# Optimization experiments

Measured on AMD Instinct MI355X. Metric: run time of the kernel, lower is better.

Reference implementation:

```python
"""Two-layer hybrid bidirectional encoder trunk (Hymba-style parallel head groups) applied to two request batches with shared weights.

Inputs: x_prompt (BATCH, SEQ, D_MODEL), x_sample (DEC_BATCH, DEC_SEQ, D_MODEL), plus per-layer weights stacked on a leading DEPTH axis.
Outputs: (y_prompt (BATCH, SEQ, D_MODEL), y_sample (DEC_BATCH, DEC_SEQ, D_MODEL)).
Each layer: x += W_out [A(h) | B(h) | C(h)], h = RMSNorm(x) W_in (columns partitioned among mixers);
            x += ConvGatedMLP(RMSNorm(x)).  Final RMSNorm.
  A: windowed GQA (+-128) with learned per-head sink logit, ALiBi, banded 128-blocks.
  B: differential attention (Diff-Transformer), dense bidirectional, ALiBi, 128-query blocks.
  C: LongNet dilated attention, 3 head groups with (window, dilation) = (128,1),(512,4),(2048,16),
     centred offsets, keys gathered by stride, groups combined by softmax denominators, ALiBi.
"""
import math
import jax, jax.numpy as jnp
from jax import lax
import numpy as np

D_MODEL = 1024
BATCH = 1
SEQ = 16384
DEPTH = 2
DEC_BATCH = 8
DEC_SEQ = 4096

HEAD_DIM = 64
BLOCK = 128
EPS = 1e-6
SUBLN_EPS = 1e-5
NEG = -1e30
A_HEADS = 4
A_KV_HEADS = 2
A_WINDOW = 128
B_HEADS = 4
B_VDIM = 2 * HEAD_DIM
C_PAIRS = ((128, 1), (512, 4), (2048, 16))
C_GROUPS = 3
C_HEADS = 4
C_REACH = 1024
D_FF = 2816
CONV_W = 3
A_Q = A_HEADS * HEAD_DIM
A_KV = A_KV_HEADS * HEAD_DIM
B_QK = B_HEADS * 2 * HEAD_DIM
B_V = B_HEADS * B_VDIM
C_QKV = C_GROUPS * C_HEADS * HEAD_DIM
D_IN = A_Q + 2 * A_KV + 2 * B_QK + B_V + 3 * C_QKV
D_MIX = A_Q + B_V + C_HEADS * HEAD_DIM


def rmsnorm(x, g, eps=EPS):
    xf = x.astype(jnp.float32)
    y = xf * lax.rsqrt(jnp.mean(xf * xf, axis=-1, keepdims=True) + eps)
    return (y * g.astype(jnp.float32)).astype(x.dtype)


def alibi_slopes(n):
    return jnp.asarray(2.0 ** (-8.0 * np.arange(1, n + 1) / n), dtype=jnp.float32)


def c_offsets():
    return jnp.asarray(np.stack([d * np.arange(-(w // (2 * d)), w // (2 * d) + 1) for (w, d) in C_PAIRS]), dtype=jnp.int32)


def window_gqa_sink(q, k, v, sink):
    B, S = q.shape[0], q.shape[1]
    nb = S // BLOCK
    g = A_HEADS // A_KV_HEADS
    scale = HEAD_DIM ** -0.5
    qb = q.astype(jnp.float32).reshape(B, nb, BLOCK, A_KV_HEADS, g, HEAD_DIM)
    pad = ((0, 0), (BLOCK, BLOCK), (0, 0), (0, 0))

    def band(t):
        tb = jnp.pad(t.astype(jnp.float32), pad).reshape(B, nb + 2, BLOCK, A_KV_HEADS, HEAD_DIM)
        return jnp.concatenate([tb[:, :-2], tb[:, 1:-1], tb[:, 2:]], axis=2)

    kb, vb = band(k), band(v)
    qi = jnp.arange(BLOCK)[:, None]
    kc = jnp.arange(3 * BLOCK)[None, :]
    dist = kc - BLOCK - qi
    s_pos = jnp.arange(nb)[:, None, None] * BLOCK + kc[None] - BLOCK
    valid = (jnp.abs(dist)[None] <= A_WINDOW) & (s_pos >= 0) & (s_pos < S)
    slopes = alibi_slopes(A_HEADS).reshape(A_KV_HEADS, g)
    logits = jnp.einsum('bnqhgd,bnkhd->bnhgqk', qb, kb) * scale
    logits = logits - slopes[:, :, None, None] * jnp.abs(dist).astype(jnp.float32)
    logits = jnp.where(valid[None, :, None, None], logits, NEG)
    sink_b = sink.astype(jnp.float32).reshape(A_KV_HEADS, g)[:, :, None, None]
    m = jnp.maximum(jnp.max(logits, axis=-1, keepdims=True), sink_b)
    p = jnp.exp(logits - m)
    den = jnp.sum(p, axis=-1, keepdims=True) + jnp.exp(sink_b - m)
    o = jnp.einsum('bnhgqk,bnkhd->bnqhgd', p / den, vb)
    return o.reshape(B, S, A_HEADS * HEAD_DIM).astype(q.dtype)


def diff_attention(q, k, v, lam, lam_init, subln_g):
    B, S = q.shape[0], q.shape[1]
    nb = S // BLOCK
    scale = HEAD_DIM ** -0.5
    slopes = alibi_slopes(B_HEADS)
    kf = k.astype(jnp.float32)
    vf = v.astype(jnp.float32)
    qb = jnp.moveaxis(q.astype(jnp.float32).reshape(B, nb, BLOCK, B_HEADS, 2, HEAD_DIM), 1, 0)
    kpos = jnp.arange(S)

    def one_block(args):
        qblk, i = args
        qpos = i * BLOCK + jnp.arange(BLOCK)
        logits = jnp.einsum('bqhmd,bkhmd->bhmqk', qblk, kf) * scale
        logits = logits - slopes[:, None, None, None] * jnp.abs(qpos[:, None] - kpos[None, :]).astype(jnp.float32)
        a = jax.nn.softmax(logits, axis=-1)
        w = a[:, :, 0] - lam * a[:, :, 1]
        return jnp.einsum('bhqk,bkhe->bqhe', w, vf)

    o = lax.map(one_block, (qb, jnp.arange(nb)))
    o = jnp.moveaxis(o, 0, 1).reshape(B, S, B_HEADS, B_VDIM)
    o = rmsnorm(o, subln_g, SUBLN_EPS) * (1.0 - lam_init)
    return o.reshape(B, S, B_HEADS * B_VDIM).astype(q.dtype)


def dilated_attention(q, k, v):
    B, S = q.shape[0], q.shape[1]
    nb = S // BLOCK
    scale = HEAD_DIM ** -0.5
    span = BLOCK + 2 * C_REACH
    offs = c_offsets()
    slopes = alibi_slopes(C_GROUPS * C_HEADS).reshape(C_GROUPS, C_HEADS)
    pad = ((0, 0), (C_REACH, C_REACH), (0, 0), (0, 0), (0, 0))
    kp = jnp.pad(k.astype(jnp.float32), pad)
    vp = jnp.pad(v.astype(jnp.float32), pad)
    qb = jnp.moveaxis(q.astype(jnp.float32).reshape(B, nb, BLOCK, C_GROUPS, C_HEADS, HEAD_DIM), 1, 0)
    loc = jnp.arange(BLOCK)[:, None, None] + C_REACH + offs[None]
    gidx = jnp.arange(C_GROUPS)[None, :, None]
    dpen = jnp.abs(offs).astype(jnp.float32)[:, None, :]

    def one_block(args):
        qblk, i = args
        ks = lax.dynamic_slice_in_dim(kp, i * BLOCK, span, axis=1)
        vs = lax.dynamic_slice_in_dim(vp, i * BLOCK, span, axis=1)
        kg = ks[:, loc, gidx]
        vg = vs[:, loc, gidx]
        spos = i * BLOCK + jnp.arange(BLOCK)[:, None, None] + offs[None]
        valid = (spos >= 0) & (spos < S)
        logits = jnp.einsum('bqghd,bqgjhd->bqghj', qblk, kg) * scale
        logits = logits - slopes[:, :, None] * dpen
        logits = jnp.where(valid[None, :, :, None, :], logits, NEG)
        lse = jax.nn.logsumexp(logits, axis=-1)
        og = jnp.einsum('bqghj,bqgjhd->bqghd', jnp.exp(logits - lse[..., None]), vg)
        wg = jax.nn.softmax(lse, axis=2)
        return jnp.einsum('bqgh,bqghd->bqhd', wg, og)

    o = lax.map(one_block, (qb, jnp.arange(nb)))
    return jnp.moveaxis(o, 0, 1).reshape(B, S, C_HEADS * HEAD_DIM).astype(q.dtype)


def conv_gated_mlp(h, w_up, conv_w, conv_b, w_down):
    u = h @ w_up
    up = jnp.pad(u, ((0, 0), (1, 1), (0, 0)))
    u = up[:, :-2] * conv_w[0] + up[:, 1:-1] * conv_w[1] + up[:, 2:] * conv_w[2] + conv_b
    gate, val = jnp.split(u, 2, axis=-1)
    return (jax.nn.silu(gate) * val) @ w_down


def trunk(x, ln1, w_in, a_sink, lam_q1, lam_k1, lam_q2, lam_k2, subln, w_out,
          ln2, w_up, conv_w, conv_b, w_down, ln_f):
    B, S = x.shape[0], x.shape[1]
    cuts = np.cumsum([A_Q, A_KV, A_KV, B_QK, B_QK, B_V, C_QKV, C_QKV])
    for l in range(DEPTH):
        h = rmsnorm(x, ln1[l])
        proj = h @ w_in[l]
        aq, ak, av, bq, bk, bv, cq, ck, cv = jnp.split(proj, [int(c) for c in cuts], axis=-1)
        o_a = window_gqa_sink(aq.reshape(B, S, A_HEADS, HEAD_DIM),
                              ak.reshape(B, S, A_KV_HEADS, HEAD_DIM),
                              av.reshape(B, S, A_KV_HEADS, HEAD_DIM), a_sink[l])
        lam_init = 0.8 - 0.6 * math.exp(-0.3 * l)
        lam = (jnp.exp(jnp.sum(lam_q1[l].astype(jnp.float32) * lam_k1[l].astype(jnp.float32)))
               - jnp.exp(jnp.sum(lam_q2[l].astype(jnp.float32) * lam_k2[l].astype(jnp.float32))) + lam_init)
        o_b = diff_attention(bq.reshape(B, S, B_HEADS, 2, HEAD_DIM),
                             bk.reshape(B, S, B_HEADS, 2, HEAD_DIM),
                             bv.reshape(B, S, B_HEADS, B_VDIM), lam, lam_init, subln[l])
        cshape = (B, S, C_GROUPS, C_HEADS, HEAD_DIM)
        o_c = dilated_attention(cq.reshape(cshape), ck.reshape(cshape), cv.reshape(cshape))
        x = x + jnp.concatenate([o_a, o_b, o_c], axis=-1) @ w_out[l]
        x = x + conv_gated_mlp(rmsnorm(x, ln2[l]), w_up[l], conv_w[l], conv_b[l], w_down[l])
    return rmsnorm(x, ln_f)


def setup_inputs(seed: int = 0) -> dict:
    key = jax.random.key(seed)
    ks = jax.random.split(key, 20)
    f32 = jnp.float32
    nrm = lambda k, s, sc: jax.random.normal(k, s, f32) * sc
    return {
        "x_prompt": nrm(ks[0], (BATCH, SEQ, D_MODEL), 1.0),
        "x_sample": nrm(ks[1], (DEC_BATCH, DEC_SEQ, D_MODEL), 1.0),
        "ln1": 1.0 + nrm(ks[2], (DEPTH, D_MODEL), 0.02),
        "w_in": nrm(ks[3], (DEPTH, D_MODEL, D_IN), D_MODEL ** -0.5),
        "a_sink": nrm(ks[4], (DEPTH, A_HEADS), 0.5),
        "lam_q1": nrm(ks[5], (DEPTH, HEAD_DIM), 0.1),
        "lam_k1": nrm(ks[6], (DEPTH, HEAD_DIM), 0.1),
        "lam_q2": nrm(ks[7], (DEPTH, HEAD_DIM), 0.1),
        "lam_k2": nrm(ks[8], (DEPTH, HEAD_DIM), 0.1),
        "subln": 1.0 + nrm(ks[9], (DEPTH, B_VDIM), 0.02),
        "w_out": nrm(ks[10], (DEPTH, D_MIX, D_MODEL), 0.5 * D_MIX ** -0.5),
        "ln2": 1.0 + nrm(ks[11], (DEPTH, D_MODEL), 0.02),
        "w_up": nrm(ks[12], (DEPTH, D_MODEL, 2 * D_FF), D_MODEL ** -0.5),
        "conv_w": nrm(ks[13], (DEPTH, CONV_W, 2 * D_FF), CONV_W ** -0.5),
        "conv_b": nrm(ks[14], (DEPTH, 2 * D_FF), 0.02),
        "w_down": nrm(ks[15], (DEPTH, D_FF, D_MODEL), 0.5 * D_FF ** -0.5),
        "ln_f": 1.0 + nrm(ks[16], (D_MODEL,), 0.02),
    }


def reference(x_prompt, x_sample, ln1, w_in, a_sink, lam_q1, lam_k1, lam_q2, lam_k2, subln,
              w_out, ln2, w_up, conv_w, conv_b, w_down, ln_f):
    y_prompt = trunk(x_prompt, ln1, w_in, a_sink, lam_q1, lam_k1, lam_q2, lam_k2, subln, w_out,
                     ln2, w_up, conv_w, conv_b, w_down, ln_f)
    y_sample = trunk(x_sample, ln1, w_in, a_sink, lam_q1, lam_k1, lam_q2, lam_k2, subln, w_out,
                     ln2, w_up, conv_w, conv_b, w_down, ln_f)
    return (y_prompt, y_sample)
```

## Files before the change

kernel.hip:

```cpp
#include <hip/hip_runtime.h>
#include <hip/hip_cooperative_groups.h>
#include <cstdio>
#include <cstdint>
#include <cmath>
namespace cg = cooperative_groups;
namespace pg8 {
#define PG8_LAS __attribute__((address_space(3)))
typedef unsigned short bf16_t;
typedef short bf16x8 __attribute__((ext_vector_type(8)));
typedef float f32x4 __attribute__((ext_vector_type(4)));
typedef unsigned u32x4 __attribute__((ext_vector_type(4)));
constexpr int BM = 256, BK = 64, HALF = 128, HTB = HALF * BK * 2  , STAGE_BYTES = 8 * HTB, NXCD = 8, WGM = 8;

__host__ __device__ __forceinline__ int lds_byte(int r, int c) { const int st = (r >> 4) * 2 + (c >> 5), rr = r & 15, cc = c & 31, ob = rr * 64 + cc * 2; return st * 1024 + (ob ^ (((ob >> 9) & 1) << 5)); }
__host__ __device__ __forceinline__ void stage_rc(int b, int& R, int& C) { const int st = b / 1024, sb = b % 1024, swz = sb ^ (((sb >> 9) & 1) << 5); R = (st >> 1) * 16 + swz / 64; C = (st & 1) * 32 + (swz % 64) / 2; }
__host__ __device__ __forceinline__ int perm32(int rho) { const int n = rho >> 4, i = rho & 15; return 8 * (i >> 2) + 4 * n + (i & 3); }

struct Unit { int pm, pn; };
struct Gemm { const bf16_t* A; const bf16_t* Bt; int M, N, K; int a_rows = 256; };

struct StaticOrder {
    int nM, nN, nwg, G, c;
    __host__ __device__ void init(int M, int N, int G_, int c_) { nM = M / BM; nN = N / BM; nwg = nM * nN; G = G_; c = c_; }
    __host__ __device__ bool next(int i, Unit& u) const {
// ... 289 lines not shown
#define XB_TOP      3328
#define XB_TOPGEN   3392
#define XCD_BAR_WORDS 3456
#define XB_SPIN_CAP (1u << 18)

__device__ __forceinline__ unsigned xb_ld(unsigned* p)              { return __hip_atomic_load(p, __ATOMIC_RELAXED, __HIP_MEMORY_SCOPE_AGENT); }
__device__ __forceinline__ unsigned xb_add(unsigned* p, unsigned v) { return __hip_atomic_fetch_add(p, v, __ATOMIC_RELAXED, __HIP_MEMORY_SCOPE_AGENT); }
__device__ __forceinline__ unsigned xb_xcc_id() { return (unsigned)__builtin_amdgcn_s_getreg((3 << 11) | 20) & 0xFu; }
#define XB_SPIN(cond, bar) do { unsigned _sp = 0; while (cond) { __builtin_amdgcn_s_sleep(1); \
    if ((++_sp & 255u) == 0u) { if (xb_ld(&(bar)[XB_TMO])) break; if (_sp > XB_SPIN_CAP) { atomicAdd(&(bar)[XB_TMO], 1u); break; } } } } while (0)

struct XcdBarrier {
    unsigned* bar; unsigned x;
    volatile LAS unsigned* st;
};

__device__ __forceinline__ XcdBarrier xcd_barrier_post(unsigned* bar, volatile LAS unsigned* st) {
    XcdBarrier b; b.bar = bar; b.x = xb_xcc_id(); b.st = st;
    if (threadIdx.x == 0) (void)xb_add(&bar[XB_XCNT(b.x)], 1u);
    return b;
}
__device__ __forceinline__ void xcd_barrier_complete(unsigned* bar, unsigned x, unsigned& nloc, unsigned& nx) {
    const unsigned G = gridDim.x * gridDim.y * gridDim.z;
    unsigned sum, cnt, mine, sp = 0u;
    for (;;) {
        sum = 0u; cnt = 0u; mine = 0u;
#pragma unroll
        for (unsigned j = 0; j < 16; ++j) { const unsigned c = xb_ld(&bar[XB_XCNT(j)]); sum += c; cnt += (c > 0u) ? 1u : 0u; mine = (j == x) ? c : mine; }
        if (sum == G) break;
        __builtin_amdgcn_s_sleep(1);
        if ((++sp & 255u) == 0u) { if (xb_ld(&bar[XB_TMO])) break; if (sp > XB_SPIN_CAP) { atomicAdd(&bar[XB_TMO], 1u); break; } }
    }
    nloc = mine > 0u ? mine : 1u; nx = cnt > 0u ? cnt : 1u;
}

__device__ __forceinline__ void xcd_barrier(const XcdBarrier& b) {
    asm volatile("s_waitcnt vmcnt(0)" ::: "memory");
    __syncthreads();
    if (threadIdx.x == 0) {
        unsigned* bar = b.bar;
        __builtin_amdgcn_s_waitcnt(0);
        unsigned nloc = b.st[0], nx = b.st[1];
        if (nloc == 0u) { xcd_barrier_complete(bar, b.x, nloc, nx); b.st[0] = nloc; b.st[1] = nx; }
        const unsigned old = xb_add(&bar[XB_XSUB(b.x)], 1u);
        const unsigned gen = old / nloc;
        if (old + 1u == (gen + 1u) * nloc) {
            __builtin_amdgcn_fence(__ATOMIC_RELEASE, "agent");
            asm volatile("s_waitcnt vmcnt(0)" ::: "memory");
            const unsigned og = xb_add(&bar[XB_TOP], 1u);
            const unsigned tg = og / nx;
            if (og + 1u == (tg + 1u) * nx) xb_add(&bar[XB_TOPGEN], 1u);
            else XB_SPIN(xb_ld(&bar[XB_TOPGEN]) == tg, bar);
            __builtin_amdgcn_fence(__ATOMIC_ACQUIRE, "agent");
            xb_add(&bar[XB_XGEN(b.x)], 1u);
            asm volatile("s_waitcnt vmcnt(0)" ::: "memory");
        } else {
            XB_SPIN(xb_ld(&bar[XB_XGEN(b.x)]) == gen, bar);
            __builtin_amdgcn_fence(__ATOMIC_ACQUIRE, "agent");
            asm volatile("s_waitcnt vmcnt(0)" ::: "memory");
        }
    }
    __syncthreads();
}
typedef unsigned short bf16_t;
typedef short bf16x8 __attribute__((ext_vector_type(8)));
typedef short s16x4 __attribute__((ext_vector_type(4)));
typedef float f32x16 __attribute__((ext_vector_type(16)));
typedef float f32x4 __attribute__((ext_vector_type(4)));
typedef float f32x2 __attribute__((ext_vector_type(2)));
typedef unsigned u32x4 __attribute__((ext_vector_type(4)));
typedef unsigned u32x2 __attribute__((ext_vector_type(2)));

constexpr int DM = 1024, DIN = 4352, DFF = 2816, DUP = 2 * DFF, DEPTH = 2;
constexpr int CH_ROWS = 16384, NCHUNK = 3;
constexpr int TW = 784;
constexpr int T_C = 0, T_L = 768;
constexpr float LOG2E = 1.4426950408889634f, LN2 = 0.6931471805599453f;
constexpr float QSCALE = 0.125f * LOG2E;
constexpr size_t MiB = 1u << 20;
constexpr size_t WS_WIN = 0, WS_WOUT = 18 * MiB, WS_WUP = 22 * MiB, WS_WDN = 44 * MiB, WS_HB = 56 * MiB, WS_PROJ = 88 * MiB, WS_TMP = 264 * MiB, WS_CTL = 394 * MiB, WS_XB = 395 * MiB, WS_SSQ = 459 * MiB, WS_END = 460 * MiB;
constexpr int LDS_BYTES = 147456 + 256 + 8192;
constexpr int NTHREADS = 512;

struct Args { const float* in[17]; float* out; unsigned char* ws; };

__device__ __forceinline__ float wave_sum(float v) {
#pragma unroll
    for (int o = 1; o < 64; o <<= 1) v += __shfl_xor(v, o);
    return v;
}
__device__ __forceinline__ unsigned f2bf(float f) { unsigned u = __builtin_bit_cast(unsigned, f); return (u + 0x7fffu + ((u >> 16) & 1u)) >> 16; }
__device__ __forceinline__ unsigned pk2(float lo, float hi) { return f2bf(lo) | (f2bf(hi) << 16); }
__device__ __forceinline__ float bf2f(unsigned short b) { return __builtin_bit_cast(float, (unsigned)b << 16); }

__device__ __forceinline__ void transpose_item(const float* W, int K, int N, bf16_t* WT, LAS float* scr, int item, int lane, const float* gain, bool gate_perm = false) {
    const int nblk = N / 32, kb = item / nblk, nb = item % nblk, k0 = 64 * kb, n0 = 32 * nb;
#pragma unroll 8
    for (int i = 0; i < 32; ++i) { const int kk = 2 * i + (lane >> 5); scr[kk * 33 + (lane & 31)] = W[(size_t)(k0 + kk) * N + n0 + (lane & 31)] * (gain ? gain[k0 + kk] : 1.f); }
    asm volatile("s_waitcnt lgkmcnt(0)" ::: "memory");
    const int c = lane & 7;
    const int half_ = N / 2, v_ = n0 >= half_ ? n0 - half_ : n0, d0 = gate_perm ? 256 * (v_ / 128) + (n0 >= half_ ? 128 : 0) + (v_ % 128) : n0;
#pragma unroll
    for (int j = 0; j < 4; ++j) { const int n = (lane >> 3) + 8 * j; const LAS float* s = scr + (8 * c) * 33 + n;
        u32x4 o; o.x = pk2(s[0 * 33], s[1 * 33]); o.y = pk2(s[2 * 33], s[3 * 33]); o.z = pk2(s[4 * 33], s[5 * 33]); o.w = pk2(s[6 * 33], s[7 * 33]);
        *(u32x4*)(WT + (size_t)(d0 + n) * K + k0 + 8 * c) = o; }
    asm volatile("s_waitcnt lgkmcnt(0)" ::: "memory");
}

__device__ __forceinline__ void rms_row_to_bf16(const float* xrow, const float* gain, bf16_t* orow, int lane) {
    const f32x4* xr = (const f32x4*)xrow + lane; const f32x4* gr = (const f32x4*)gain + lane;
    f32x4 v[4]; float s = 0.f;
#pragma unroll
    for (int j = 0; j < 4; ++j) { v[j] = xr[64 * j]; s += (v[j].x * v[j].x + v[j].y * v[j].y) + (v[j].z * v[j].z + v[j].w * v[j].w); }
    const float rstd = 1.f / sqrtf(wave_sum(s) * (1.f / DM) + 1e-6f);
    u32x2* o8 = (u32x2*)orow + lane;
#pragma unroll
    for (int j = 0; j < 4; ++j) { const f32x4 g = gr[64 * j]; u32x2 w; w.x = pk2(v[j].x * rstd * g.x, v[j].y * rstd * g.y); w.y = pk2(v[j].z * rstd * g.z, v[j].w * rstd * g.w); o8[64 * j] = w; }
}
__device__ __forceinline__ void rms_row_f32(float* xrow, const float* gain, int lane) {
    f32x4* xr = (f32x4*)xrow + lane; const f32x4* gr = (const f32x4*)gain + lane;
    f32x4 v[4]; float s = 0.f;
#pragma unroll
    for (int j = 0; j < 4; ++j) { v[j] = xr[64 * j]; s += (v[j].x * v[j].x + v[j].y * v[j].y) + (v[j].z * v[j].z + v[j].w * v[j].w); }
    const float rstd = 1.f / sqrtf(wave_sum(s) * (1.f / DM) + 1e-6f);
#pragma unroll
    for (int j = 0; j < 4; ++j) { const f32x4 g = gr[64 * j]; xr[64 * j] = v[j] * rstd * g; }
}

constexpr int KSTR = 144;
constexpr int ATT_K_OFF = 0, ATT_V_OFF = 2 * 64 * KSTR, ATT_SCR_OFF = ATT_V_OFF + 2 * 64 * 320;
__device__ __forceinline__ int crow(int r, int hi) { return (r & 3) + 8 * (r >> 2) + 4 * hi; }
typedef short v4i16_t __attribute__((ext_vector_type(4)));
__device__ __forceinline__ s16x4 vtr(const LAS unsigned char* p) { return __builtin_bit_cast(s16x4, __builtin_amdgcn_ds_read_tr16_b64_v4i16((LAS v4i16_t*)p)); }

template <int VD, bool WIN>
__device__ __forceinline__ void attn_unit(LAS unsigned char* lds, const bf16_t* Qp, const bf16_t* Kp, const bf16_t* Vp, size_t pitch,
                                          int q0, int L, float slope2, int W, float m_init, float l_init,
                                          float* Oout, size_t opitch, float* lse_out, size_t lpitch, bf16_t* Obf) {
    constexpr int VSTR = VD * 2 + 64, ND = VD / 32, VCH = VD / 8, VLD = 64 * VCH / NTHREADS;
    int tid_l = threadIdx.x; asm volatile("" : "+v"(tid_l)); const int tid = tid_l, lane = tid & 63, r32 = lane & 31, hi = lane >> 5, wid = __builtin_amdgcn_readfirstlane(tid >> 6);
    const int qw = q0 + wid * 32;
    int tlo = 0, thi = L / 64;
    if (WIN) { const int a = q0 - W; tlo = a > 0 ? a / 64 : 0; const int b = q0 + 256 + W; thi = (b < L ? b : L) / 64; }
    bf16x8 qr[4];
    { const bf16_t* qrow = Qp + (size_t)(qw + r32) * pitch + hi * 8;
#pragma unroll
      for (int d0 = 0; d0 < 4; ++d0) qr[d0] = *(const bf16x8*)(qrow + d0 * 16); }
    f32x16 o[ND];
#pragma unroll
    for (int d = 0; d < ND; ++d)
#pragma unroll
        for (int r = 0; r < 16; ++r) o[d][r] = 0.f;
    float m = m_init, l = hi == 0 ? l_init : 0.f;
    LAS float* wsf = (LAS float*)(lds + ATT_SCR_OFF) + wid * 64;
    const int krow = tid >> 3, kch = tid & 7;
    u32x4 kreg; u32x4 vreg[VLD];
#define ATT_GLOAD(t) do { kreg = *(const u32x4*)(Kp + (size_t)(64 * (t) + krow) * pitch + kch * 8); \
        _Pragma("unroll") for (int i_ = 0; i_ < VLD; ++i_) { const int idx_ = tid + NTHREADS * i_; vreg[i_] = *(const u32x4*)(Vp + (size_t)(64 * (t) + idx_ / VCH) * pitch + (idx_ % VCH) * 8); } } while (0)
#define ATT_LSTORE(b) do { *(LAS u32x4*)(lds + ATT_K_OFF + (b) * 64 * KSTR + krow * KSTR + kch * 16) = kreg; \
        _Pragma("unroll") for (int i_ = 0; i_ < VLD; ++i_) { const int idx_ = tid + NTHREADS * i_; *(LAS u32x4*)(lds + ATT_V_OFF + (b) * 64 * VSTR + (idx_ / VCH) * VSTR + (idx_ % VCH) * 16) = vreg[i_]; } } while (0)
    const int n = thi - tlo;
    ATT_GLOAD(tlo); ATT_LSTORE(0); __syncthreads();
    const float Wf = (float)W;
    for (int i = 0; i < n; ++i) {
        const int t = tlo + i, buf = i & 1;
        if (i + 1 < n) ATT_GLOAD(t + 1);
        bool active = true;
        if (WIN) { const int kb = 64 * t; active = (kb + 63 >= qw - W) && (kb <= qw + 31 + W); }
        if (active) {
            const LAS unsigned char* Kb = lds + ATT_K_OFF + buf * 64 * KSTR + r32 * KSTR + hi * 16;
            f32x16 p0, p1;
#pragma unroll
            for (int r = 0; r < 16; ++r) { p0[r] = 0.f; p1[r] = 0.f; }
#pragma unroll
            for (int d0 = 0; d0 < 4; ++d0) {
                const bf16x8 a0 = *(const LAS bf16x8*)(Kb + d0 * 32), a1 = *(const LAS bf16x8*)(Kb + 32 * KSTR + d0 * 32);
                p0 = __builtin_amdgcn_mfma_f32_32x32x16_bf16(a0, qr[d0], p0, 0, 0, 0);
                p1 = __builtin_amdgcn_mfma_f32_32x32x16_bf16(a1, qr[d0], p1, 0, 0, 0);
                if (d0 & 1) __builtin_amdgcn_sched_barrier(0);
            }
            const float dq = (float)(64 * t + 4 * hi - (qw + r32));
            float rm = -INFINITY;
#pragma unroll
            for (int r = 0; r < 16; ++r) {
                const float t0 = dq + (float)((r & 3) + 8 * (r >> 2)), t1 = t0 + 32.f;
                p0[r] = __builtin_fmaf(-slope2, __builtin_fabsf(t0), p0[r]);
                p1[r] = __builtin_fmaf(-slope2, __builtin_fabsf(t1), p1[r]);
                if (WIN) { if (__builtin_fabsf(t0) > Wf) p0[r] = -INFINITY; if (__builtin_fabsf(t1) > Wf) p1[r] = -INFINITY; }
                rm = __builtin_fmaxf(rm, __builtin_fmaxf(p0[r], p1[r]));
            }
            rm = __builtin_fmaxf(rm, __shfl_xor(rm, 32));
            if (__any(rm > m)) {
                const float mn = __builtin_fmaxf(m, rm); const float f = __builtin_amdgcn_exp2f(m - mn); m = mn; l *= f;
                if (hi == 0) wsf[r32] = f;
#pragma unroll
                for (int r = 0; r < 16; ++r) { const float fr = wsf[crow(r, hi)];
#pragma unroll
                    for (int d = 0; d < ND; ++d) o[d][r] *= fr; }
            }
            float ls = 0.f;
#pragma unroll
            for (int r = 0; r < 16; ++r) { p0[r] = __builtin_amdgcn_exp2f(p0[r] - m); p1[r] = __builtin_amdgcn_exp2f(p1[r] - m); ls += p0[r] + p1[r]; }
            l += ls;
            u32x4 pw[4];
#pragma unroll
            for (int c = 0; c < 4; ++c) {
                const f32x16& P = (c >> 1) ? p1 : p0; const int b = 8 * (c & 1);
                pw[c].x = cvt_pk(P[b + 0], P[b + 1]); pw[c].y = cvt_pk(P[b + 2], P[b + 3]); pw[c].z = cvt_pk(P[b + 4], P[b + 5]); pw[c].w = cvt_pk(P[b + 6], P[b + 7]);
            }
            const LAS unsigned char* Vb = lds + ATT_V_OFF + buf * 64 * VSTR + (4 * hi + ((lane & 15) >> 2)) * VSTR + (16 * ((lane >> 4) & 1) + 4 * (lane & 3)) * 2;
#pragma unroll
            for (int c = 0; c < 4; ++c)
#pragma unroll
                for (int d = 0; d < ND; ++d) {
                    const s16x4 vlo = vtr(Vb + c * 16 * VSTR + d * 64), vhi = vtr(Vb + c * 16 * VSTR + 8 * VSTR + d * 64);
                    const bf16x8 vf = (bf16x8){vlo[0], vlo[1], vlo[2], vlo[3], vhi[0], vhi[1], vhi[2], vhi[3]};
                    o[d] = __builtin_amdgcn_mfma_f32_32x32x16_bf16(__builtin_bit_cast(bf16x8, pw[c]), vf, o[d], 0, 0, 0);
                    if (d == ND - 1) __builtin_amdgcn_sched_barrier(0);
                }
        }
        if (i + 1 < n) ATT_LSTORE(buf ^ 1);
        __syncthreads();
    }
#undef ATT_GLOAD
#undef ATT_LSTORE
    l += __shfl_xor(l, 32);
    if (hi == 0) wsf[r32] = 1.f / l;
#pragma unroll
    for (int r = 0; r < 16; ++r) { const float ir = wsf[crow(r, hi)];
        if (Obf != nullptr) { bf16_t* orow = Obf + (size_t)(qw + crow(r, hi)) * opitch + r32;
#pragma unroll
            for (int d = 0; d < ND; ++d) orow[d * 32] = (bf16_t)f2bf(o[d][r] * ir);
        } else { float* orow = Oout + (size_t)(qw + crow(r, hi)) * opitch + r32;
#pragma unroll
            for (int d = 0; d < ND; ++d) orow[d * 32] = o[d][r] * ir; } }
    if (lse_out != nullptr && hi == 0) lse_out[(size_t)(qw + r32) * lpitch] = (m + __builtin_log2f(l)) * LN2;
    __syncthreads();
}

__device__ __forceinline__ void row_to_bf16_ssq(const float* xrow, bf16_t* orow, float* ssq, int lane) {
    const f32x4* xr = (const f32x4*)xrow + lane;
    f32x4 v[4]; float s = 0.f;
#pragma unroll
    for (int j = 0; j < 4; ++j) { v[j] = xr[64 * j]; s += (v[j].x * v[j].x + v[j].y * v[j].y) + (v[j].z * v[j].z + v[j].w * v[j].w); }
    s = wave_sum(s);
    u32x2* o8 = (u32x2*)orow + lane;
#pragma unroll
    for (int j = 0; j < 4; ++j) { u32x2 w; w.x = pk2(v[j].x, v[j].y); w.y = pk2(v[j].z, v[j].w); o8[64 * j] = w; }
    if (lane == 0) *ssq = s;
}
constexpr int BK_OFF = 0, BV_OFF = 2 * 64 * KSTR, BSCR_OFF = BV_OFF + 3 * 64 * 320, ATT_O0_OFF = BSCR_OFF + 2048;
static_assert(ATT_O0_OFF + 65536 <= 147456, "B attention LDS map");
constexpr float B_THR = 6.0f;
#ifndef B_LATE
#define B_LATE(w) false
#endif
__device__ __forceinline__ float max3f(float a, float b, float c) { float r; asm("v_max3_f32 %0, %1, %2, %3" : "=v"(r) : "v"(a), "v"(b), "v"(c)); return r; }
__device__ __forceinline__ void attn_b_unit(LAS unsigned char* lds, const bf16_t* base, int h, int q0, int L, float slope2_, float lam,
                                            const float* subln_l, float postscale, bf16_t* mix) {
    constexpr int VD = 128, VSTR = VD * 2 + 64, ND = 4, VCH = 16, VLD = 2;
    int tid_l = threadIdx.x; asm volatile("" : "+v"(tid_l)); const int tid = tid_l, lane = tid & 63, r32 = lane & 31, hi = lane >> 5, wid = __builtin_amdgcn_readfirstlane(tid >> 6);
    const int qw = q0 + wid * 32, NT = L / 64, c0 = q0 / 64;
    LAS float* wsf = (LAS float*)(lds + BSCR_OFF) + wid * 64;
    const bool late = B_LATE(wid);
    const int krow = tid >> 3, kch = tid & 7;
    const bf16_t* Vp = base + 1536 + h * 128;
    const float qposf_ = (float)(qw + r32);
    for (int mp = 0; mp < 2; ++mp) {
        const bf16_t* Qp = base + 512 + (h * 2 + mp) * 64; const bf16_t* Kp = base + 1024 + (h * 2 + mp) * 64;
        bf16x8 qr[4];
        { const bf16_t* qrow = Qp + (size_t)(qw + r32) * DIN + hi * 8;
#pragma unroll
          for (int d0 = 0; d0 < 4; ++d0) qr[d0] = *(const bf16x8*)(qrow + d0 * 16); }
        f32x16 o[ND];
#pragma unroll
        for (int d = 0; d < ND; ++d)
#pragma unroll
            for (int r = 0; r < 16; ++r) o[d][r] = 0.f;
        float mref = 0.f, l = 0.f;
        u32x4 kreg; u32x4 vreg[VLD];
        const unsigned koff = (unsigned)(krow * DIN + kch * 8) * 2u, voff = (unsigned)((tid >> 4) * DIN + (tid & 15) * 8) * 2u;
#define ATT_GLOAD(t) do { const char* kt_ = (const char*)Kp + (size_t)(t) * (64 * DIN * 2); const char* vt_ = (const char*)Vp + (size_t)(t) * (64 * DIN * 2); \
        kreg = *(const u32x4*)(kt_ + koff); vreg[0] = *(const u32x4*)(vt_ + voff); vreg[1] = *(const u32x4*)(vt_ + 32 * DIN * 2 + voff); } while (0)
#define ATT_LSTORE(b, vs) do { *(LAS u32x4*)(lds + BK_OFF + (b) * 64 * KSTR + krow * KSTR + kch * 16) = kreg; \
        *(LAS u32x4*)(lds + BV_OFF + (vs) * 64 * VSTR + (tid >> 4) * VSTR + (tid & 15) * 16) = vreg[0]; *(LAS u32x4*)(lds + BV_OFF + (vs) * 64 * VSTR + ((tid >> 4) + 32) * VSTR + (tid & 15) * 16) = vreg[1]; } while (0)
#define VFRAG(x, d) (bf16x8){x[d][0][0], x[d][0][1], x[d][0][2], x[d][0][3], x[d][1][0], x[d][1][1], x[d][1][2], x[d][1][3]}
#define PV_LOAD01(vs) do { \
        const LAS unsigned char* Vb = lds + BV_OFF + (vs) * 64 * VSTR + (4 * hi + ((lane & 15) >> 2)) * VSTR + (16 * ((lane >> 4) & 1) + 4 * (lane & 3)) * 2; \
        _Pragma("unroll") for (int d = 0; d < ND; ++d) { va[d][0] = vtr(Vb + d * 64); va[d][1] = vtr(Vb + 8 * VSTR + d * 64); } \
        _Pragma("unroll") for (int d = 0; d < ND; ++d) { vb2[d][0] = vtr(Vb + 16 * VSTR + d * 64); vb2[d][1] = vtr(Vb + 16 * VSTR + 8 * VSTR + d * 64); } \
        __builtin_amdgcn_sched_barrier(0); } while (0)
#define PV_MMA(vs) do { \
        const LAS unsigned char* Vb = lds + BV_OFF + (vs) * 64 * VSTR + (4 * hi + ((lane & 15) >> 2)) * VSTR + (16 * ((lane >> 4) & 1) + 4 * (lane & 3)) * 2; \
        _Pragma("unroll") for (int d = 0; d < ND; ++d) o[d] = __builtin_amdgcn_mfma_f32_32x32x16_bf16(__builtin_bit_cast(bf16x8, pw[0]), VFRAG(va, d), o[d], 0, 0, 0); \
        __builtin_amdgcn_sched_barrier(0); \
        _Pragma("unroll") for (int d = 0; d < ND; ++d) { va[d][0] = vtr(Vb + 32 * VSTR + d * 64); va[d][1] = vtr(Vb + 32 * VSTR + 8 * VSTR + d * 64); } \
        __builtin_amdgcn_sched_barrier(0); \
        _Pragma("unroll") for (int d = 0; d < ND; ++d) o[d] = __builtin_amdgcn_mfma_f32_32x32x16_bf16(__builtin_bit_cast(bf16x8, pw[1]), VFRAG(vb2, d), o[d], 0, 0, 0); \
        __builtin_amdgcn_sched_barrier(0); \
        _Pragma("unroll") for (int d = 0; d < ND; ++d) { vb2[d][0] = vtr(Vb + 48 * VSTR + d * 64); vb2[d][1] = vtr(Vb + 48 * VSTR + 8 * VSTR + d * 64); } \
        __builtin_amdgcn_sched_barrier(0); \
        _Pragma("unroll") for (int d = 0; d < ND; ++d) o[d] = __builtin_amdgcn_mfma_f32_32x32x16_bf16(__builtin_bit_cast(bf16x8, pw[2]), VFRAG(va, d), o[d], 0, 0, 0); \
        _Pragma("unroll") for (int d = 0; d < ND; ++d) o[d] = __builtin_amdgcn_mfma_f32_32x32x16_bf16(__builtin_bit_cast(bf16x8, pw[3]), VFRAG(vb2, d), o[d], 0, 0, 0); \
        __builtin_amdgcn_sched_barrier(0); } while (0)
        int first = 1; asm volatile("" : "+s"(first));
#define B_TILE(i_) ((i_) < 4 ? c0 + (i_) : ((i_) - 4 < c0 ? (i_) - 4 : (i_)))
        int t = B_TILE(0);
        int vs_prev = 2, vs_cur = 0, vs_next = 1;
        u32x4 pw[4];
        ATT_GLOAD(t); ATT_LSTORE(0, 0); __syncthreads();
        for (int i = 0; i < NT; ++i) {
            const int buf = i & 1;
            int tn = 0;
            if (i + 1 < NT) { tn = B_TILE(i + 1); ATT_GLOAD(tn); }
            s16x4 va[ND][2], vb2[ND][2];
            if (late && !first) { PV_LOAD01(vs_prev); PV_MMA(vs_prev); }
            f32x16 p0, p1;
            const int kb = 64 * t;
            float slope2 = slope2_, qposf = qposf_; asm volatile("" : "+v"(slope2), "+v"(qposf));
            if (kb + 63 < qw || kb > qw + 31) {
                const float sg = (kb > qw) ? -slope2 : slope2;
                const float b0 = sg * ((float)(kb + 4 * hi) - qposf) - mref, b1 = b0 + 32.f * sg;
#pragma unroll
                for (int r = 0; r < 16; ++r) { const float kv = (float)((r & 3) + 8 * (r >> 2)); p0[r] = __builtin_fmaf(sg, kv, b0); p1[r] = __builtin_fmaf(sg, kv, b1); }
            } else {
                const float dq = (float)(kb + 4 * hi) - qposf;
#pragma unroll
                for (int r = 0; r < 16; ++r) { const float t0 = dq + (float)((r & 3) + 8 * (r >> 2)); p0[r] = __builtin_fmaf(-slope2, __builtin_fabsf(t0), -mref); p1[r] = __builtin_fmaf(-slope2, __builtin_fabsf(t0 + 32.f), -mref); }
            }
            const LAS unsigned char* Kb = lds + BK_OFF + buf * 64 * KSTR + r32 * KSTR + hi * 16;
            bf16x8 kf[8];
#pragma unroll
            for (int d0 = 0; d0 < 4; ++d0) { kf[2 * d0] = *(const LAS bf16x8*)(Kb + d0 * 32); kf[2 * d0 + 1] = *(const LAS bf16x8*)(Kb + 32 * KSTR + d0 * 32); }
            __builtin_amdgcn_sched_barrier(0);
#pragma unroll
            for (int d0 = 0; d0 < 4; ++d0) {
                p0 = __builtin_amdgcn_mfma_f32_32x32x16_bf16(kf[2 * d0], qr[d0], p0, 0, 0, 0);
                p1 = __builtin_amdgcn_mfma_f32_32x32x16_bf16(kf[2 * d0 + 1], qr[d0], p1, 0, 0, 0);
            }
            if (!late) PV_LOAD01(vs_cur);
            asm volatile("s_nop 15\n\ts_nop 7" : "+v"(p0), "+v"(p1));
            float rm = max3f(p0[0], p1[0], p0[1]);
#pragma unroll
            for (int r = 1; r < 15; ++r) rm = max3f(rm, p1[r], p0[r + 1]);
            rm = max3f(rm, p1[15], rm);
            rm = max3f(rm, __shfl_xor(rm, 32), rm);
            if (first || __any(rm > B_THR)) {
                const float delta = (first || rm > B_THR) ? rm : 0.f; const float f = __builtin_amdgcn_exp2f(-delta); mref += delta; l *= f;
#pragma unroll
                for (int r = 0; r < 16; ++r) { p0[r] -= delta; p1[r] -= delta; }
                {
                    if (hi == 0) wsf[r32] = f;
#pragma unroll
                    for (int r = 0; r < 16; ++r) { const float fr = wsf[crow(r, hi)];
#pragma unroll
                        for (int d = 0; d < ND; ++d) o[d][r] *= fr; }
                }
            }
            float ls0 = 0.f, ls1 = 0.f;
#pragma unroll
            for (int r = 0; r < 16; ++r) { p0[r] = __builtin_amdgcn_exp2f(p0[r]); p1[r] = __builtin_amdgcn_exp2f(p1[r]); ls0 += p0[r]; ls1 += p1[r]; }
            l += ls0 + ls1;
#pragma unroll
            for (int c = 0; c < 4; ++c) {
                const f32x16& P = (c >> 1) ? p1 : p0; const int b = 8 * (c & 1);
                pw[c].x = cvt_pk(P[b + 0], P[b + 1]); pw[c].y = cvt_pk(P[b + 2], P[b + 3]); pw[c].z = cvt_pk(P[b + 4], P[b + 5]); pw[c].w = cvt_pk(P[b + 6], P[b + 7]);
            }
            __builtin_amdgcn_sched_barrier(0);
            if (!late) PV_MMA(vs_cur);
            first = 0;
            if (i + 1 < NT) ATT_LSTORE(buf ^ 1, vs_next);
            t = tn;
            { const int tmp_ = vs_prev; vs_prev = vs_cur; vs_cur = vs_next; vs_next = tmp_; }
            __syncthreads();
        }
        if (late) { s16x4 va[ND][2], vb2[ND][2]; PV_LOAD01(vs_prev); PV_MMA(vs_prev); }
#undef PV_LOAD01
#undef PV_MMA
#undef B_TILE
#undef VFRAG
#undef ATT_GLOAD
#undef ATT_LSTORE
        l += __shfl_xor(l, 32);
        if (hi == 0) wsf[r32] = 1.f / l;
        int lane_e = lane, qw_e = qw; asm volatile("" : "+v"(lane_e)); asm volatile("" : "+s"(qw_e));
        const int r32 = lane_e & 31, hi = lane_e >> 5, qw = qw_e;
        LAS unsigned* o0buf = (LAS unsigned*)(lds + ATT_O0_OFF) + wid * 2048 + lane_e;
        if (mp == 0) {
#pragma unroll
            for (int d = 0; d < ND; ++d)
#pragma unroll
                for (int r = 0; r < 16; r += 2) { const float i0 = wsf[crow(r, hi)], i1 = wsf[crow(r + 1, hi)]; o0buf[(d * 8 + (r >> 1)) * 64] = cvt_pk(o[d][r] * i0, o[d][r + 1] * i1); }
        } else {
            float gs[ND];
#pragma unroll
            for (int d = 0; d < ND; ++d) gs[d] = subln_l[d * 32 + r32] * postscale;
#pragma unroll
            for (int r = 0; r < 16; r += 2) {
                const float i0 = wsf[crow(r, hi)], i1 = wsf[crow(r + 1, hi)];
                float v0[ND], v1[ND]; float s0 = 0.f, s1 = 0.f;
#pragma unroll
                for (int d = 0; d < ND; ++d) { const unsigned w = o0buf[(d * 8 + (r >> 1)) * 64];
                    v0[d] = __builtin_bit_cast(float, w << 16) - lam * (o[d][r] * i0); v1[d] = __builtin_bit_cast(float, w & 0xffff0000u) - lam * (o[d][r + 1] * i1);
                    s0 += v0[d] * v0[d]; s1 += v1[d] * v1[d]; }
#pragma unroll
                for (int sh = 1; sh < 32; sh <<= 1) { s0 += __shfl_xor(s0, sh); s1 += __shfl_xor(s1, sh); }
                const float r0 = 1.f / sqrtf(s0 * (1.f / 128.f) + 1e-5f), r1 = 1.f / sqrtf(s1 * (1.f / 128.f) + 1e-5f);
                bf16_t* row0 = mix + (size_t)(qw + crow(r, hi)) * DM + r32; bf16_t* row1 = mix + (size_t)(qw + crow(r + 1, hi)) * DM + r32;
#pragma unroll
                for (int d = 0; d < ND; ++d) { row0[d * 32] = (bf16_t)f2bf(v0[d] * r0 * gs[d]); row1[d * 32] = (bf16_t)f2bf(v1[d] * r1 * gs[d]); }
            }
        }
        __syncthreads();
    }
}
__device__ __forceinline__ float alibi_slope(int i, int n) { return exp2f(-8.0f * (float)(i + 1) / (float)n); }
struct Ctx { int tid, lane, wave, G, cu, gw, NGW; };

__device__ __forceinline__ void ph_weights(const Args& a, const Ctx& c, LAS unsigned char* lds) {
    unsigned char* ws = a.ws;
    bf16_t* WinT = (bf16_t*)(ws + WS_WIN); bf16_t* WoutT = (bf16_t*)(ws + WS_WOUT); bf16_t* WupT = (bf16_t*)(ws + WS_WUP); bf16_t* WdnT = (bf16_t*)(ws + WS_WDN);
    const float* w_in = a.in[3]; const float* w_out = a.in[10]; const float* w_up = a.in[12]; const float* w_down = a.in[15];
    LAS float* scr = (LAS float*)(lds + c.wave * 16384);
    constexpr int I_IN = (DM / 64) * (DIN / 32), I_OUT = (DM / 64) * (DM / 32), I_UP = (DM / 64) * (DUP / 32), I_DN = (DFF / 64) * (DM / 32);
    constexpr int PER_L = I_IN + I_OUT + I_UP + I_DN;
    for (int it = c.gw; it < DEPTH * PER_L; it += c.NGW) {
        const int l = it / PER_L; int r = it % PER_L;
        if (r < I_IN) { transpose_item(w_in + (size_t)l * DM * DIN, DM, DIN, WinT + (size_t)l * DIN * DM, scr, r, c.lane, a.in[2] + l * DM); continue; } r -= I_IN;
        if (r < I_OUT) { transpose_item(w_out + (size_t)l * DM * DM, DM, DM, WoutT + (size_t)l * DM * DM, scr, r, c.lane, nullptr); continue; } r -= I_OUT;
        if (r < I_UP) { transpose_item(w_up + (size_t)l * DM * DUP, DM, DUP, WupT + (size_t)l * DUP * DM, scr, r, c.lane, a.in[11] + l * DM, true); continue; } r -= I_UP;
        transpose_item(w_down + (size_t)l * DFF * DM, DFF, DM, WdnT + (size_t)l * DM * DFF, scr, r, c.lane, nullptr);
    }
}
__device__ __forceinline__ const float* chunk_in(const Args& a, int ch) { return ch == 0 ? a.in[0] : a.in[1] + (size_t)(ch - 1) * CH_ROWS * DM; }
__device__ __forceinline__ float* chunk_out(const Args& a, int ch) { return a.out + (size_t)ch * CH_ROWS * DM; }

__device__ __forceinline__ void ph_norm_bf16(const Ctx& c, const float* xsrc, const float* gain, bf16_t* HB) {
    for (int r = c.gw; r < CH_ROWS; r += c.NGW) rms_row_to_bf16(xsrc + (size_t)r * DM, gain, HB + (size_t)r * DM, c.lane);
}
__device__ __forceinline__ void ph_final_norm(const Ctx& c, float* xo, const float* gain) {
    for (int r = c.gw; r < CH_ROWS; r += c.NGW) rms_row_f32(xo + (size_t)r * DM, gain, c.lane);
}

__device__ __forceinline__ void ph_attn(const Args& a, const Ctx& c, LAS unsigned char* lds, int ch, int layer) {
    const bf16_t* PROJ = (const bf16_t*)(a.ws + WS_PROJ); float* TMP = (float*)(a.ws + WS_TMP);
    const int SL = ch == 0 ? 16384 : 4096, sl_shift = ch == 0 ? 14 : 12;
    const int cu = c.cu, G = c.G;
#ifndef SKIP_B
    {
        const float lam_init = layer == 0 ? 0.2f : (0.8f - 0.6f * 0.7408182206817179f);
        const float s1 = wave_sum(a.in[5][layer * 64 + c.lane] * a.in[6][layer * 64 + c.lane]);
        const float s2 = wave_sum(a.in[7][layer * 64 + c.lane] * a.in[8][layer * 64 + c.lane]);
        const float lam = expf(s1) - expf(s2) + lam_init;
        bf16_t* HBm = (bf16_t*)(a.ws + WS_HB);
#ifdef PROBE_B2
        for (int rep_ = 0; rep_ < 2; ++rep_)
#endif
        for (int u = cu; u < 256; u += G) {
            int seq, h, qb; const int xcd = u & 7, idx = u >> 3;
            if (ch == 0) { seq = 0; h = xcd >> 1; qb = (xcd & 1) * 32 + idx; }
            else { const int pair = xcd * 2 + (idx >> 4); seq = pair >> 2; h = pair & 3; qb = idx & 15; }
            const size_t rb = (size_t)seq * SL;
            attn_b_unit(lds, PROJ + rb * DIN, h, qb * 256, SL, alibi_slope(h, 4) * LOG2E, lam, a.in[9] + layer * 128, 1.f - lam_init, HBm + rb * DM + 256 + h * 128);
        }
    }
#endif
#ifndef SKIP_AC
#ifdef PROBE_AC2
    for (int rep_ = 0; rep_ < 2; ++rep_)
#endif
    for (int uu = cu; uu < 1024; uu += G) {
        const bf16_t *qp, *kp, *vp; size_t pitch, opitch, lpitch; int q0, L, W; float slope2, m_init, l_init; float *op, *lp; bf16_t* obf;
        if (uu < 256) {
            const int hq = uu >> 6, blk = uu & 63;
            const int seq = (blk * 256) >> sl_shift, qb = blk - ((seq << sl_shift) >> 8);
            const size_t rb = (size_t)seq * SL; const bf16_t* base = PROJ + rb * DIN;
            qp = base + hq * 64; kp = base + 256 + (hq >> 1) * 64; vp = base + 384 + (hq >> 1) * 64; pitch = DIN; q0 = qb * 256; L = SL;
            slope2 = alibi_slope(hq, 4) * LOG2E; W = 128; m_init = a.in[4][layer * 4 + hq] * LOG2E; l_init = 1.f;
            op = nullptr; obf = (bf16_t*)(a.ws + WS_HB) + rb * DM + hq * 64; opitch = DM; lp = nullptr; lpitch = 0;
        } else {
            const int uc = uu - 256;
            const int gh = uc >> 6, blk = uc & 63, gq = gh >> 2;
            const int dsh = 2 * gq, d = 1 << dsh;
            const int seq = (blk * 256) >> sl_shift, b2 = blk - ((seq << sl_shift) >> 8);
            const int nbr = (SL >> dsh) >> 8;
            const int res = b2 / nbr, qb = b2 % nbr;
            const size_t rb = (size_t)seq * SL + res; const bf16_t* base = PROJ + rb * DIN;
            qp = base + 2048 + gh * 64; kp = base + 2816 + gh * 64; vp = base + 3584 + gh * 64; pitch = (size_t)DIN * d; q0 = qb * 256; L = SL >> dsh;
            slope2 = alibi_slope(gh, 12) * (float)d * LOG2E; W = 64; m_init = -1e30f; l_init = 0.f;
            op = TMP + rb * TW + T_C + gh * 64; obf = nullptr; opitch = (size_t)TW * d; lp = TMP + rb * TW + T_L + gh; lpitch = (size_t)TW * d;
        }
        attn_unit<64, true>(lds, qp, kp, vp, pitch, q0, L, slope2, W, m_init, l_init, op, opitch, lp, lpitch, obf);
    }
#endif
}

__device__ __forceinline__ void ph_combine(const Args& a, const Ctx& c, int layer) {
    const float* TMP = (const float*)(a.ws + WS_TMP); bf16_t* HB = (bf16_t*)(a.ws + WS_HB);
    { float* S2 = (float*)(a.ws + WS_SSQ) + 2 * CH_ROWS; for (int r = c.cu * NTHREADS + c.tid; r < CH_ROWS; r += c.G * NTHREADS) S2[r] = 0.f; }
    const int nitems = CH_ROWS * 32;
#pragma unroll 2
    for (int it = c.cu * NTHREADS + c.tid; it < nitems; it += c.G * NTHREADS) {
        const int r = it >> 5, h = (it >> 3) & 3, d8 = (it & 7) * 8;
        const float* tr = TMP + (size_t)r * TW;
        const float l0 = tr[T_L + h], l1 = tr[T_L + 4 + h], l2 = tr[T_L + 8 + h];
        const f32x4 a0 = *(const f32x4*)(tr + T_C + h * 64 + d8), a1 = *(const f32x4*)(tr + T_C + h * 64 + d8 + 4);
        const f32x4 b0 = *(const f32x4*)(tr + T_C + (4 + h) * 64 + d8), b1 = *(const f32x4*)(tr + T_C + (4 + h) * 64 + d8 + 4);
        const f32x4 c0 = *(const f32x4*)(tr + T_C + (8 + h) * 64 + d8), c1 = *(const f32x4*)(tr + T_C + (8 + h) * 64 + d8 + 4);
        const float mx = fmaxf(l0, fmaxf(l1, l2));
        float w0 = __expf(l0 - mx), w1 = __expf(l1 - mx), w2 = __expf(l2 - mx);
        const float inv = 1.f / (w0 + w1 + w2); w0 *= inv; w1 *= inv; w2 *= inv;
        const f32x4 o0 = a0 * w0 + b0 * w1 + c0 * w2, o1 = a1 * w0 + b1 * w1 + c1 * w2;
        u32x4 o; o.x = pk2(o0.x, o0.y); o.y = pk2(o0.z, o0.w); o.z = pk2(o1.x, o1.y); o.w = pk2(o1.z, o1.w);
        *(u32x4*)(HB + (size_t)r * DM + 768 + h * 64 + d8) = o;
    }
}

__device__ __forceinline__ void ph_conv(const Args& a, const Ctx& c, int ch, int layer) {
    const int par = ch & 1;
    const bf16_t* UB = (const bf16_t*)(a.ws + WS_PROJ); bf16_t* GB = (bf16_t*)(a.ws + WS_TMP);
    const int SL = ch == 0 ? 16384 : 4096;
    const float* cw = a.in[13] + (size_t)layer * 3 * DUP; const float* cb = a.in[14] + (size_t)layer * DUP;
    constexpr int NCG = DFF / 8, RB = 16;
    const int nitems = (CH_ROWS / RB) * NCG;
    { float* S1 = (float*)(a.ws + WS_SSQ) + par * CH_ROWS; for (int r = c.cu * NTHREADS + c.tid; r < CH_ROWS; r += c.G * NTHREADS) S1[r] = 0.f; }
    for (int it = c.cu * NTHREADS + c.tid; it < nitems; it += c.G * NTHREADS) {
        const int cg8 = it % NCG, rb = it / NCG, c0 = cg8 * 8, r0 = rb * RB;
        f32x4 wg[3][2], wv[3][2], bg[2], bv[2];
#pragma unroll
// ... 151 lines not shown
```

Before: 7.096 ms.

## Batch K/V staging in windowed attention and interleave softmax with PV MFMAs

The generic attention unit now loads K/V tiles in groups of six into separate LDS slots, so it synchronises once per group instead of double-buffering one tile per iteration. The differential-attention loop is reworked so ALiBi bias setup, the second QK MFMA chain, exp2, bf16 packing and the PV MFMAs are interleaved in quarters behind sched barriers, and the deferred 'late' PV path is removed. The goal is to hide VALU and LDS latency behind matrix-core work and cut barrier count. In exchange it uses more LDS and registers, which may lower occupancy, and it gives up the cross-iteration load/compute overlap within each group.

```diff
diff --git a/kernel.hip b/kernel.hip
--- a/kernel.hip
+++ b/kernel.hip
@@ -465,23 +465,26 @@
 #pragma unroll
         for (int r = 0; r < 16; ++r) o[d][r] = 0.f;
     float m = m_init, l = hi == 0 ? l_init : 0.f;
-    LAS float* wsf = (LAS float*)(lds + ATT_SCR_OFF) + wid * 64;
+    LAS float* wsf = (LAS float*)(lds + 6 * (64 * KSTR + 64 * (VD * 2 + 64))) + wid * 64;
+    static_assert(VD == 64, "grouped staging is sized for 64-wide values");
+    constexpr int SLOT = 64 * KSTR + 64 * VSTR, GRP = 6;
     const int krow = tid >> 3, kch = tid & 7;
-    u32x4 kreg; u32x4 vreg[VLD];
-#define ATT_GLOAD(t) do { kreg = *(const u32x4*)(Kp + (size_t)(64 * (t) + krow) * pitch + kch * 8); \
-        _Pragma("unroll") for (int i_ = 0; i_ < VLD; ++i_) { const int idx_ = tid + NTHREADS * i_; vreg[i_] = *(const u32x4*)(Vp + (size_t)(64 * (t) + idx_ / VCH) * pitch + (idx_ % VCH) * 8); } } while (0)
-#define ATT_LSTORE(b) do { *(LAS u32x4*)(lds + ATT_K_OFF + (b) * 64 * KSTR + krow * KSTR + kch * 16) = kreg; \
-        _Pragma("unroll") for (int i_ = 0; i_ < VLD; ++i_) { const int idx_ = tid + NTHREADS * i_; *(LAS u32x4*)(lds + ATT_V_OFF + (b) * 64 * VSTR + (idx_ / VCH) * VSTR + (idx_ % VCH) * 16) = vreg[i_]; } } while (0)
-    const int n = thi - tlo;
-    ATT_GLOAD(tlo); ATT_LSTORE(0); __syncthreads();
     const float Wf = (float)W;
-    for (int i = 0; i < n; ++i) {
-        const int t = tlo + i, buf = i & 1;
-        if (i + 1 < n) ATT_GLOAD(t + 1);
+    for (int g0 = tlo; g0 < thi; g0 += GRP) {
+        const int ng = thi - g0 < GRP ? thi - g0 : GRP;
+        u32x4 kr[GRP], vr[GRP];
+#pragma unroll
+        for (int j = 0; j < GRP; ++j) if (j < ng) { kr[j] = *(const u32x4*)(Kp + (size_t)(64 * (g0 + j) + krow) * pitch + kch * 8); vr[j] = *(const u32x4*)(Vp + (size_t)(64 * (g0 + j) + krow) * pitch + kch * 8); }
+        if (g0 != tlo) __syncthreads();
+#pragma unroll
+        for (int j = 0; j < GRP; ++j) if (j < ng) { *(LAS u32x4*)(lds + j * SLOT + krow * KSTR + kch * 16) = kr[j]; *(LAS u32x4*)(lds + j * SLOT + 64 * KSTR + krow * VSTR + kch * 16) = vr[j]; }
+        __syncthreads();
+      for (int j = 0; j < ng; ++j) {
+        const int t = g0 + j;
         bool active = true;
         if (WIN) { const int kb = 64 * t; active = (kb + 63 >= qw - W) && (kb <= qw + 31 + W); }
         if (active) {
-            const LAS unsigned char* Kb = lds + ATT_K_OFF + buf * 64 * KSTR + r32 * KSTR + hi * 16;
+            const LAS unsigned char* Kb = lds + j * SLOT + r32 * KSTR + hi * 16;
             f32x16 p0, p1;
 #pragma unroll
             for (int r = 0; r < 16; ++r) { p0[r] = 0.f; p1[r] = 0.f; }
@@ -521,7 +524,7 @@
                 const f32x16& P = (c >> 1) ? p1 : p0; const int b = 8 * (c & 1);
                 pw[c].x = cvt_pk(P[b + 0], P[b + 1]); pw[c].y = cvt_pk(P[b + 2], P[b + 3]); pw[c].z = cvt_pk(P[b + 4], P[b + 5]); pw[c].w = cvt_pk(P[b + 6], P[b + 7]);
             }
-            const LAS unsigned char* Vb = lds + ATT_V_OFF + buf * 64 * VSTR + (4 * hi + ((lane & 15) >> 2)) * VSTR + (16 * ((lane >> 4) & 1) + 4 * (lane & 3)) * 2;
+            const LAS unsigned char* Vb = lds + j * SLOT + 64 * KSTR + (4 * hi + ((lane & 15) >> 2)) * VSTR + (16 * ((lane >> 4) & 1) + 4 * (lane & 3)) * 2;
 #pragma unroll
             for (int c = 0; c < 4; ++c)
 #pragma unroll
@@ -532,11 +535,8 @@
                     if (d == ND - 1) __builtin_amdgcn_sched_barrier(0);
                 }
         }
-        if (i + 1 < n) ATT_LSTORE(buf ^ 1);
-        __syncthreads();
-    }
-#undef ATT_GLOAD
-#undef ATT_LSTORE
+      }
+    }
     l += __shfl_xor(l, 32);
     if (hi == 0) wsf[r32] = 1.f / l;
 #pragma unroll
@@ -626,32 +626,40 @@
             const int buf = i & 1;
             int tn = 0;
             if (i + 1 < NT) { tn = B_TILE(i + 1); ATT_GLOAD(tn); }
-            s16x4 va[ND][2], vb2[ND][2];
-            if (late && !first) { PV_LOAD01(vs_prev); PV_MMA(vs_prev); }
             f32x16 p0, p1;
             const int kb = 64 * t;
             float slope2 = slope2_, qposf = qposf_; asm volatile("" : "+v"(slope2), "+v"(qposf));
-            if (kb + 63 < qw || kb > qw + 31) {
-                const float sg = (kb > qw) ? -slope2 : slope2;
-                const float b0 = sg * ((float)(kb + 4 * hi) - qposf) - mref, b1 = b0 + 32.f * sg;
-#pragma unroll
-                for (int r = 0; r < 16; ++r) { const float kv = (float)((r & 3) + 8 * (r >> 2)); p0[r] = __builtin_fmaf(sg, kv, b0); p1[r] = __builtin_fmaf(sg, kv, b1); }
-            } else {
-                const float dq = (float)(kb + 4 * hi) - qposf;
-#pragma unroll
-                for (int r = 0; r < 16; ++r) { const float t0 = dq + (float)((r & 3) + 8 * (r >> 2)); p0[r] = __builtin_fmaf(-slope2, __builtin_fabsf(t0), -mref); p1[r] = __builtin_fmaf(-slope2, __builtin_fabsf(t0 + 32.f), -mref); }
-            }
             const LAS unsigned char* Kb = lds + BK_OFF + buf * 64 * KSTR + r32 * KSTR + hi * 16;
             bf16x8 kf[8];
 #pragma unroll
-            for (int d0 = 0; d0 < 4; ++d0) { kf[2 * d0] = *(const LAS bf16x8*)(Kb + d0 * 32); kf[2 * d0 + 1] = *(const LAS bf16x8*)(Kb + 32 * KSTR + d0 * 32); }
+            for (int d0 = 0; d0 < 4; ++d0) { kf[d0] = *(const LAS bf16x8*)(Kb + d0 * 32); kf[4 + d0] = *(const LAS bf16x8*)(Kb + 32 * KSTR + d0 * 32); }
+            const LAS unsigned char* Vb = lds + BV_OFF + vs_cur * 64 * VSTR + (4 * hi + ((lane & 15) >> 2)) * VSTR + (16 * ((lane >> 4) & 1) + 4 * (lane & 3)) * 2;
+            s16x4 va[ND][2], vb2[ND][2];
+            const bool offdiag = (kb + 63 < qw || kb > qw + 31);
+            const float dq = (float)(kb + 4 * hi) - qposf;
+#define QK_P0(INIT0, INIT1) do { \
+            _Pragma("unroll") for (int r = 0; r < 16; ++r) { const float kv = (float)((r & 3) + 8 * (r >> 2)); p0[r] = INIT0; } \
+            __builtin_amdgcn_sched_barrier(0); \
+            _Pragma("unroll") for (int d0 = 0; d0 < 4; ++d0) { \
+                p0 = __builtin_amdgcn_mfma_f32_32x32x16_bf16(kf[d0], qr[d0], p0, 0, 0, 0); \
+                _Pragma("unroll") for (int r = 4 * d0; r < 4 * d0 + 4; ++r) { const float kv = (float)((r & 3) + 8 * (r >> 2) + 32); p1[r] = INIT1; } \
+                __builtin_amdgcn_sched_barrier(0); } } while (0)
+            if (offdiag) {
+                const float sg = (kb > qw) ? -slope2 : slope2, b0 = sg * dq - mref;
+                QK_P0(__builtin_fmaf(sg, kv, b0), __builtin_fmaf(sg, kv, b0));
+            } else {
+                const float nmref = -mref;
+                QK_P0(__builtin_fmaf(-slope2, __builtin_fabsf(dq + kv), nmref), __builtin_fmaf(-slope2, __builtin_fabsf(dq + kv), nmref));
+            }
+#undef QK_P0
+#pragma unroll
+            for (int d = 0; d < ND; ++d) { va[d][0] = vtr(Vb + d * 64); va[d][1] = vtr(Vb + 8 * VSTR + d * 64); }
+#pragma unroll
+            for (int d = 0; d < ND; ++d) { vb2[d][0] = vtr(Vb + 16 * VSTR + d * 64); vb2[d][1] = vtr(Vb + 16 * VSTR + 8 * VSTR + d * 64); }
             __builtin_amdgcn_sched_barrier(0);
 #pragma unroll
-            for (int d0 = 0; d0 < 4; ++d0) {
-                p0 = __builtin_amdgcn_mfma_f32_32x32x16_bf16(kf[2 * d0], qr[d0], p0, 0, 0, 0);
-                p1 = __builtin_amdgcn_mfma_f32_32x32x16_bf16(kf[2 * d0 + 1], qr[d0], p1, 0, 0, 0);
-            }
-            if (!late) PV_LOAD01(vs_cur);
+            for (int d0 = 0; d0 < 4; ++d0) p1 = __builtin_amdgcn_mfma_f32_32x32x16_bf16(kf[4 + d0], qr[d0], p1, 0, 0, 0);
+            __builtin_amdgcn_sched_barrier(0);
             asm volatile("s_nop 15\n\ts_nop 7" : "+v"(p0), "+v"(p1));
             float rm = max3f(p0[0], p1[0], p0[1]);
 #pragma unroll
@@ -672,22 +680,47 @@
             }
             float ls0 = 0.f, ls1 = 0.f;
 #pragma unroll
-            for (int r = 0; r < 16; ++r) { p0[r] = __builtin_amdgcn_exp2f(p0[r]); p1[r] = __builtin_amdgcn_exp2f(p1[r]); ls0 += p0[r]; ls1 += p1[r]; }
+            for (int r = 0; r < 16; ++r) { p0[r] = __builtin_amdgcn_exp2f(p0[r]); ls0 += p0[r]; }
+            pw[0].x = cvt_pk(p0[0], p0[1]); pw[0].y = cvt_pk(p0[2], p0[3]); pw[0].z = cvt_pk(p0[4], p0[5]); pw[0].w = cvt_pk(p0[6], p0[7]);
+            pw[1].x = cvt_pk(p0[8], p0[9]); pw[1].y = cvt_pk(p0[10], p0[11]); pw[1].z = cvt_pk(p0[12], p0[13]); pw[1].w = cvt_pk(p0[14], p0[15]);
+            __builtin_amdgcn_sched_barrier(0);
+#define VFRAG(x, d) (bf16x8){x[d][0][0], x[d][0][1], x[d][0][2], x[d][0][3], x[d][1][0], x[d][1][1], x[d][1][2], x[d][1][3]}
+#pragma unroll
+            for (int d = 0; d < ND; ++d) {
+                o[d] = __builtin_amdgcn_mfma_f32_32x32x16_bf16(__builtin_bit_cast(bf16x8, pw[0]), VFRAG(va, d), o[d], 0, 0, 0);
+                p1[2 * d] = __builtin_amdgcn_exp2f(p1[2 * d]); p1[2 * d + 1] = __builtin_amdgcn_exp2f(p1[2 * d + 1]); ls1 += p1[2 * d]; ls0 += p1[2 * d + 1];
+                __builtin_amdgcn_sched_barrier(0);
+            }
+#pragma unroll
+            for (int d = 0; d < ND; ++d) { va[d][0] = vtr(Vb + 32 * VSTR + d * 64); va[d][1] = vtr(Vb + 32 * VSTR + 8 * VSTR + d * 64); }
+            __builtin_amdgcn_sched_barrier(0);
+#pragma unroll
+            for (int d = 0; d < ND; ++d) {
+                o[d] = __builtin_amdgcn_mfma_f32_32x32x16_bf16(__builtin_bit_cast(bf16x8, pw[1]), VFRAG(vb2, d), o[d], 0, 0, 0);
+                p1[8 + 2 * d] = __builtin_amdgcn_exp2f(p1[8 + 2 * d]); p1[8 + 2 * d + 1] = __builtin_amdgcn_exp2f(p1[8 + 2 * d + 1]); ls1 += p1[8 + 2 * d]; ls0 += p1[8 + 2 * d + 1];
+                __builtin_amdgcn_sched_barrier(0);
+            }
+#pragma unroll
+            for (int d = 0; d < ND; ++d) { vb2[d][0] = vtr(Vb + 48 * VSTR + d * 64); vb2[d][1] = vtr(Vb + 48 * VSTR + 8 * VSTR + d * 64); }
             l += ls0 + ls1;
-#pragma unroll
-            for (int c = 0; c < 4; ++c) {
-                const f32x16& P = (c >> 1) ? p1 : p0; const int b = 8 * (c & 1);
-                pw[c].x = cvt_pk(P[b + 0], P[b + 1]); pw[c].y = cvt_pk(P[b + 2], P[b + 3]); pw[c].z = cvt_pk(P[b + 4], P[b + 5]); pw[c].w = cvt_pk(P[b + 6], P[b + 7]);
-            }
+            pw[2].x = cvt_pk(p1[0], p1[1]); pw[2].y = cvt_pk(p1[2], p1[3]); pw[2].z = cvt_pk(p1[4], p1[5]); pw[2].w = cvt_pk(p1[6], p1[7]);
             __builtin_amdgcn_sched_barrier(0);
-            if (!late) PV_MMA(vs_cur);
+#pragma unroll
+            for (int d = 0; d < ND; ++d) {
+                o[d] = __builtin_amdgcn_mfma_f32_32x32x16_bf16(__builtin_bit_cast(bf16x8, pw[2]), VFRAG(va, d), o[d], 0, 0, 0);
+                if (d == 0) { pw[3].x = cvt_pk(p1[8], p1[9]); pw[3].y = cvt_pk(p1[10], p1[11]); } else if (d == 1) { pw[3].z = cvt_pk(p1[12], p1[13]); pw[3].w = cvt_pk(p1[14], p1[15]); }
+                __builtin_amdgcn_sched_barrier(0);
+            }
+#pragma unroll
+            for (int d = 0; d < ND; ++d) o[d] = __builtin_amdgcn_mfma_f32_32x32x16_bf16(__builtin_bit_cast(bf16x8, pw[3]), VFRAG(vb2, d), o[d], 0, 0, 0);
+#undef VFRAG
+            __builtin_amdgcn_sched_barrier(0);
             first = 0;
             if (i + 1 < NT) ATT_LSTORE(buf ^ 1, vs_next);
             t = tn;
             { const int tmp_ = vs_prev; vs_prev = vs_cur; vs_cur = vs_next; vs_next = tmp_; }
             __syncthreads();
         }
-        if (late) { s16x4 va[ND][2], vb2[ND][2]; PV_LOAD01(vs_prev); PV_MMA(vs_prev); }
 #undef PV_LOAD01
 #undef PV_MMA
 #undef B_TILE
```

Measured after the change: 7.014 ms. About the same (-1.2%).
